# Optimization experiments

Hardware: AMD Instinct MI355X
Metric: run time of the kernel (lower is better)

## Reference

```python
import jax, jax.numpy as jnp
from jax import lax

D_MODEL = 4096
BATCH = 1
SEQ = 16384
DEPTH = 1

MIX_WIDTH = D_MODEL
POOL_WIDTH = D_MODEL // 4
POOL_WINDOWS = (2, 4, 8, 16)
POOL_GROUPS = len(POOL_WINDOWS)
POOL_GROUP_DIM = POOL_WIDTH // POOL_GROUPS
HEAD_DIM = 128
N_HEADS = (MIX_WIDTH - POOL_WIDTH) // HEAD_DIM
N_KV = 4
HPG = N_HEADS // N_KV
KV_WIDTH = N_KV * HEAD_DIM
ROT_DIM = HEAD_DIM // 4
ROPE_THETA = 500000.0
CMP_LEN = 32
CMP_STRIDE = 16
CMP_HIDDEN = 256
SLC_LEN = 64
SLC_TOPK = 16
WIN = 512
Q_BLOCK = 128
D_FF = 11008
CONV_W = 3
PLE_DIM = 256
EPS = 1e-6
NEG = -1e30
BIG = 1e9
OFF_Q = POOL_WIDTH
OFF_KV = OFF_Q + N_HEADS * HEAD_DIM
OFF_G = OFF_KV + 6 * KV_WIDTH
IN_WIDTH = OFF_G + 3 * N_HEADS


def rms_norm(x, w):
    xf = x.astype(jnp.float32)
    y = xf * lax.rsqrt(jnp.mean(xf * xf, axis=-1, keepdims=True) + EPS)
    return (y * w.astype(jnp.float32)).astype(x.dtype)


def rope_partial(x, pos):
    half = ROT_DIM // 2
    inv = ROPE_THETA ** (-jnp.arange(0, ROT_DIM, 2, dtype=jnp.float32) / ROT_DIM)
    ang = pos.astype(jnp.float32)[..., None] * inv
    cos = jnp.cos(ang)[:, :, None, :].astype(x.dtype)
    sin = jnp.sin(ang)[:, :, None, :].astype(x.dtype)
    x1 = x[..., :half]
    x2 = x[..., half:ROT_DIM]
    return jnp.concatenate([x1 * cos - x2 * sin, x2 * cos + x1 * sin, x[..., ROT_DIM:]], axis=-1)


def masked_softmax(s, mask):
    s = jnp.where(mask, s.astype(jnp.float32), NEG)
    return jax.nn.softmax(s, axis=-1) * mask.astype(jnp.float32)


def pool_mixer(u, w_pool, scale):
    B, S, _ = u.shape
    ug = u.reshape(B, S, POOL_GROUPS, POOL_GROUP_DIM).astype(jnp.float32)
    t1 = jnp.arange(1, S + 1, dtype=jnp.float32)
    outs = []
    for gi, w in enumerate(POOL_WINDOWS):
        ch = ug[:, :, gi]
        c = jnp.cumsum(ch, axis=1)
        prev = jnp.pad(c, ((0, 0), (w, 0), (0, 0)))[:, :S]
        cnt = jnp.minimum(t1, float(w))[None, :, None]
        outs.append((c - prev) / cnt - ch)
    m = jnp.stack(outs, axis=2).astype(u.dtype)
    y = jnp.einsum("bsgc,gcd->bsgd", m, w_pool).reshape(B, S, POOL_WIDTH)
    return y * scale


def compress_blocks(kv, pos_emb, w1, w2):
    B, S = kv.shape[:2]
    n_cmp = (S - CMP_LEN) // CMP_STRIDE + 1
    idx = jnp.arange(n_cmp)[:, None] * CMP_STRIDE + jnp.arange(CMP_LEN)[None, :]
    blocks = kv[:, idx] + pos_emb[None, None, :, None, :]
    blocks = blocks.transpose(0, 1, 3, 2, 4).reshape(B, n_cmp, N_KV, CMP_LEN * HEAD_DIM)
    return jax.nn.gelu(blocks @ w1) @ w2


def nsa_attention(q, k_cmp, v_cmp, k_slc, v_slc, k_win, v_win, gates):
    B, S = q.shape[:2]
    n_cmp = k_cmp.shape[1]
    n_slc = S // SLC_LEN
    topk = min(SLC_TOPK, n_slc)
    r = SLC_LEN // CMP_STRIDE
    c = CMP_LEN // CMP_STRIDE
    scale = HEAD_DIM ** -0.5
    cmp_end = jnp.arange(n_cmp) * CMP_STRIDE + CMP_LEN - 1
    kb = k_slc.reshape(B, n_slc, SLC_LEN, N_KV, HEAD_DIM).transpose(0, 3, 1, 2, 4)
    vb = v_slc.reshape(B, n_slc, SLC_LEN, N_KV, HEAD_DIM).transpose(0, 3, 1, 2, 4)
    kw = jnp.pad(k_win, ((0, 0), (WIN, 0), (0, 0), (0, 0)))
    vw = jnp.pad(v_win, ((0, 0), (WIN, 0), (0, 0), (0, 0)))
    bi = jnp.arange(B)[:, None, None, None]
    gi = jnp.arange(N_KV)[None, :, None, None]
    blk_ids = jnp.arange(n_slc)
    pad_imp = r * n_slc + 4 - n_cmp

    def block(qb):
        s0 = qb * Q_BLOCK
        t = s0 + jnp.arange(Q_BLOCK)
        qx = lax.dynamic_slice_in_dim(q, s0, Q_BLOCK, axis=1).reshape(B, Q_BLOCK, N_KV, HPG, HEAD_DIM)
        s_c = jnp.einsum("bqghd,bngd->bghqn", qx, k_cmp) * scale
        p_c = masked_softmax(s_c, cmp_end[None, :] <= t[:, None])
        o_c = jnp.einsum("bghqn,bngd->bqghd", p_c.astype(v_cmp.dtype), v_cmp)
        imp = jnp.pad(p_c.sum(axis=2), ((0, 0), (0, 0), (0, 0), (0, pad_imp)))
        imp_slc = jnp.zeros(imp.shape[:3] + (n_slc,), jnp.float32)
        for m in range(r):
            for n in range(c):
                o = m + n
                imp_slc = imp_slc + imp[..., o:o + r * n_slc:r]
        cur = (t // SLC_LEN)[:, None]
        jj = blk_ids[None, :]
        forced = (jj == 0) | (jj == cur) | (jj == cur - 1)
        sel = jnp.where(jj > cur, NEG, jnp.where(forced, BIG, imp_slc))
        _, idx = lax.top_k(sel, topk)
        ks = kb[bi, gi, idx].reshape(B, N_KV, Q_BLOCK, topk * SLC_LEN, HEAD_DIM)
        vs = vb[bi, gi, idx].reshape(B, N_KV, Q_BLOCK, topk * SLC_LEN, HEAD_DIM)
        kpos = (idx[..., None] * SLC_LEN + jnp.arange(SLC_LEN)).reshape(B, N_KV, 1, Q_BLOCK, topk * SLC_LEN)
        s_s = jnp.einsum("bqghd,bgqkd->bghqk", qx, ks) * scale
        p_s = masked_softmax(s_s, kpos <= t[None, None, None, :, None])
        o_s = jnp.einsum("bghqk,bgqkd->bqghd", p_s.astype(vs.dtype), vs)
        kband = lax.dynamic_slice_in_dim(kw, s0, WIN + Q_BLOCK, axis=1)
        vband = lax.dynamic_slice_in_dim(vw, s0, WIN + Q_BLOCK, axis=1)
        kp = s0 - WIN + jnp.arange(WIN + Q_BLOCK)
        m_w = (kp[None, :] <= t[:, None]) & (kp[None, :] > t[:, None] - WIN) & (kp[None, :] >= 0)
        s_w = jnp.einsum("bqghd,bkgd->bghqk", qx, kband) * scale
        p_w = masked_softmax(s_w, m_w)
        o_w = jnp.einsum("bghqk,bkgd->bqghd", p_w.astype(vband.dtype), vband)
        g = lax.dynamic_slice_in_dim(gates, s0, Q_BLOCK, axis=1)
        shp = (B, Q_BLOCK, N_HEADS, HEAD_DIM)
        out = (g[..., 0:1] * o_c.reshape(shp) + g[..., 1:2] * o_s.reshape(shp)
               + g[..., 2:3] * o_w.reshape(shp))
        return out.reshape(B, Q_BLOCK, N_HEADS * HEAD_DIM)

    out = lax.map(block, jnp.arange(S // Q_BLOCK))
    return out.transpose(1, 0, 2, 3).reshape(B, S, N_HEADS * HEAD_DIM)


def causal_dwconv(a, w, b):
    S = a.shape[1]
    ap = jnp.pad(a, ((0, 0), (CONV_W - 1, 0), (0, 0)))
    y = b
    for k in range(CONV_W):
        y = y + ap[:, k:k + S] * w[k]
    return y


def setup_inputs(seed: int = 0) -> dict:
    key = jax.random.key(seed)
    ks = jax.random.split(key, 32)

    def nrm(k, shape, s):
        return jax.random.normal(k, shape, jnp.float32) * s

    def gain(k, shape):
        return 1.0 + 0.02 * jax.random.normal(k, shape, jnp.float32)

    L = DEPTH
    return {
        "x": nrm(ks[0], (BATCH, SEQ, D_MODEL), 1.0),
        "p": nrm(ks[1], (DEPTH, BATCH, SEQ, PLE_DIM), 1.0),
        "positions": jnp.broadcast_to(jnp.arange(SEQ, dtype=jnp.int32)[None, :], (BATCH, SEQ)),
        "norm1_w": gain(ks[2], (L, D_MODEL)),
        "w_in": nrm(ks[3], (L, D_MODEL, IN_WIDTH), D_MODEL ** -0.5),
        "w_pool": nrm(ks[4], (L, POOL_GROUPS, POOL_GROUP_DIM, POOL_GROUP_DIM), POOL_GROUP_DIM ** -0.5),
        "pool_scale": gain(ks[5], (L, POOL_WIDTH)),
        "q_norm_w": gain(ks[6], (L, HEAD_DIM)),
        "k_norm_cmp_w": gain(ks[7], (L, HEAD_DIM)),
        "k_norm_slc_w": gain(ks[8], (L, HEAD_DIM)),
        "k_norm_win_w": gain(ks[9], (L, HEAD_DIM)),
        "cmp_pos_k": nrm(ks[10], (L, CMP_LEN, HEAD_DIM), 0.02),
        "cmp_pos_v": nrm(ks[11], (L, CMP_LEN, HEAD_DIM), 0.02),
        "cmp_k_w1": nrm(ks[12], (L, CMP_LEN * HEAD_DIM, CMP_HIDDEN), (CMP_LEN * HEAD_DIM) ** -0.5),
        "cmp_k_w2": nrm(ks[13], (L, CMP_HIDDEN, HEAD_DIM), CMP_HIDDEN ** -0.5),
        "cmp_v_w1": nrm(ks[14], (L, CMP_LEN * HEAD_DIM, CMP_HIDDEN), (CMP_LEN * HEAD_DIM) ** -0.5),
        "cmp_v_w2": nrm(ks[15], (L, CMP_HIDDEN, HEAD_DIM), CMP_HIDDEN ** -0.5),
        "w_o": nrm(ks[16], (L, MIX_WIDTH, D_MODEL), MIX_WIDTH ** -0.5),
        "norm2_w": gain(ks[17], (L, D_MODEL)),
        "w_ffn_in": nrm(ks[18], (L, D_MODEL, 2 * D_FF), D_MODEL ** -0.5),
        "conv_w": nrm(ks[19], (L, CONV_W, D_FF), CONV_W ** -0.5),
        "conv_b": nrm(ks[20], (L, D_FF), 0.01),
        "w_ffn_out": nrm(ks[21], (L, D_FF, D_MODEL), D_FF ** -0.5),
        "w_ple_proj": nrm(ks[22], (L, PLE_DIM, D_MODEL), PLE_DIM ** -0.5),
        "ple_norm_w": gain(ks[23], (L, D_MODEL)),
        "ple_gate_norm_w": gain(ks[24], (L, D_MODEL)),
        "w_ple_gate": nrm(ks[25], (L, D_MODEL, D_MODEL), D_MODEL ** -0.5),
    }


def reference(x, p, positions, norm1_w, w_in, w_pool, pool_scale, q_norm_w, k_norm_cmp_w, k_norm_slc_w,
              k_norm_win_w, cmp_pos_k, cmp_pos_v, cmp_k_w1, cmp_k_w2, cmp_v_w1, cmp_v_w2, w_o, norm2_w,
              w_ffn_in, conv_w, conv_b, w_ffn_out, w_ple_proj, ple_norm_w, ple_gate_norm_w, w_ple_gate):
    B, S, _ = x.shape
    n_cmp = (S - CMP_LEN) // CMP_STRIDE + 1
    cmp_end = jnp.arange(n_cmp) * CMP_STRIDE + CMP_LEN - 1
    pos_cmp = positions[:, cmp_end]
    h = x
    for i in range(DEPTH):
        xn = rms_norm(h, norm1_w[i])
        z = xn @ w_in[i]

        def kv(j):
            return z[..., OFF_KV + j * KV_WIDTH:OFF_KV + (j + 1) * KV_WIDTH].reshape(B, S, N_KV, HEAD_DIM)

        u = z[..., :POOL_WIDTH]
        q = z[..., OFF_Q:OFF_KV].reshape(B, S, N_HEADS, HEAD_DIM)
        q = rope_partial(rms_norm(q, q_norm_w[i]), positions)
        kc = compress_blocks(kv(0), cmp_pos_k[i], cmp_k_w1[i], cmp_k_w2[i])
        kc = rope_partial(rms_norm(kc, k_norm_cmp_w[i]), pos_cmp)
        vc = compress_blocks(kv(1), cmp_pos_v[i], cmp_v_w1[i], cmp_v_w2[i])
        k_s = rope_partial(rms_norm(kv(2), k_norm_slc_w[i]), positions)
        v_s = kv(3)
        k_w = rope_partial(rms_norm(kv(4), k_norm_win_w[i]), positions)
        v_w = kv(5)
        gates = jax.nn.sigmoid(z[..., OFF_G:].astype(jnp.float32)).astype(x.dtype).reshape(B, S, N_HEADS, 3)
        o_attn = nsa_attention(q, kc, vc, k_s, v_s, k_w, v_w, gates)
        o_pool = pool_mixer(u, w_pool[i], pool_scale[i])
        h = h + jnp.concatenate([o_pool, o_attn], axis=-1) @ w_o[i]
        hn = rms_norm(h, norm2_w[i])
        ab = hn @ w_ffn_in[i]
        a = causal_dwconv(ab[..., :D_FF], conv_w[i], conv_b[i])
        h = h + (jax.nn.silu(a) * ab[..., D_FF:]) @ w_ffn_out[i]
        e = rms_norm(p[i] @ w_ple_proj[i], ple_norm_w[i])
        g = jax.nn.sigmoid(rms_norm(h, ple_gate_norm_w[i]) @ w_ple_gate[i])
        h = h + e * g
    return h
```

## Files before the change

### kernel.hip

```cpp
#include <hip/hip_runtime.h>
#include <cstdio>
#include <cstdint>

#ifndef PROBE_DBL
#define PROBE_DBL 0
#endif
#define REP(k) _Pragma("unroll") for (int rep_ = 0; rep_ < 1 + ((PROBE_DBL >> (k)) & 1); ++rep_)
#ifndef MK_ONE_LAUNCH
#define MK_ONE_LAUNCH 1
#endif

#define LAS __attribute__((address_space(3)))
typedef unsigned short bf16_t;
typedef short bf16x8 __attribute__((ext_vector_type(8)));
typedef short s16x4 __attribute__((ext_vector_type(4)));
typedef float f32x2 __attribute__((ext_vector_type(2)));
typedef float f32x4 __attribute__((ext_vector_type(4)));
typedef float f32x16 __attribute__((ext_vector_type(16)));
typedef unsigned u32x2 __attribute__((ext_vector_type(2)));
typedef unsigned u32x4 __attribute__((ext_vector_type(4)));
typedef int i32x4 __attribute__((ext_vector_type(4)));
typedef int i32x8 __attribute__((ext_vector_type(8)));

constexpr int S_ = 16384, DM = 4096, INW = 7240, LDZ = 7424, POOLW = 1024, NH = 24, NKV = 4, HPG = 6, HD = 128;
// ... 215 lines not shown
#pragma unroll
            for (int m = 0; m < 4; ++m) { const int row = row0 + ai * HALF + m * 16; bf16_t* rowp = O + (size_t)row * ldc + col0; float s = 0.f;
#pragma unroll
                for (int bj = 0; bj < 2; ++bj) { const f32x4 v0 = acc[ai][bj][m][0], v1 = acc[ai][bj][m][1];
                    s += v0[0] * v0[0] + v0[1] * v0[1] + v0[2] * v0[2] + v0[3] * v0[3] + v1[0] * v1[0] + v1[1] * v1[1] + v1[2] * v1[2] + v1[3] * v1[3];
                    u32x4 w; w.x = cvt_pk_bf16(v0[0], v0[1]); w.y = cvt_pk_bf16(v0[2], v0[3]); w.z = cvt_pk_bf16(v1[0], v1[1]); w.w = cvt_pk_bf16(v1[2], v1[3]);
                    *(u32x4*)(rowp + bj * HALF) = w; }
                s += __shfl_xor(s, 16); s += __shfl_xor(s, 32);
                if (fq == 0) unsafeAtomicAdd(ssq + row, s); }
    }
};
struct EpiBf16Scale {
    static constexpr bool PERM = true;
    bf16_t* O; int ldc; const float* colscale;
    __device__ __forceinline__ void operator()(const f32x4 (&acc)[2][2][4][2], const Unit& u, int wr, int wc, int fr, int fq) const {
        const int row0 = u.pm * BM + wr * 64 + fr, col0 = u.pn * BM + wc * 32 + 8 * fq;
#pragma unroll
        for (int bj = 0; bj < 2; ++bj) { const f32x4 s0 = *(const f32x4*)(colscale + col0 + bj * HALF), s1 = *(const f32x4*)(colscale + col0 + bj * HALF + 4);
#pragma unroll
            for (int ai = 0; ai < 2; ++ai)
#pragma unroll
                for (int m = 0; m < 4; ++m) { bf16_t* rowp = O + (size_t)(row0 + ai * HALF + m * 16) * ldc + col0;
                    const f32x4 v0 = acc[ai][bj][m][0] * s0, v1 = acc[ai][bj][m][1] * s1;
                    u32x4 w; w.x = cvt_pk_bf16(v0[0], v0[1]); w.y = cvt_pk_bf16(v0[2], v0[3]); w.z = cvt_pk_bf16(v1[0], v1[1]); w.w = cvt_pk_bf16(v1[2], v1[3]);
                    *(u32x4*)(rowp + bj * HALF) = w; } }
    }
};
struct EpiResF32 {
    static constexpr bool PERM = false;
    const float* base; float* C; int ldc; int row_off;
    __device__ __forceinline__ void operator()(const f32x4 (&acc)[2][2][4][2], const Unit& u, int wr, int wc, int fr, int fq) const {
        const int row0 = u.pm * BM + wr * 64 + fr + row_off, col0 = u.pn * BM + wc * 32 + 4 * fq;
#pragma unroll
        for (int ai = 0; ai < 2; ++ai)
#pragma unroll
            for (int m = 0; m < 4; ++m) { const size_t off = (size_t)(row0 + ai * HALF + m * 16) * ldc + col0;
#pragma unroll
                for (int bj = 0; bj < 2; ++bj)
#pragma unroll
                    for (int n = 0; n < 2; ++n) { const f32x4 b = *(const f32x4*)(base + off + bj * HALF + n * 16); *(f32x4*)(C + off + bj * HALF + n * 16) = b + acc[ai][bj][m][n]; }
                asm volatile("" ::: "memory"); }
    }
};
template <bool FP8OUT>
struct EpiResNormT {
    static constexpr bool PERM = false;
    const float* base; float* C; bf16_t* XN; const float* nw; float* ssq; int ldc;
    __device__ __forceinline__ void operator()(const f32x4 (&acc)[2][2][4][2], const Unit& u, int wr, int wc, int fr, int fq) const {
        const int row0 = u.pm * BM + wr * 64 + fr, col0 = u.pn * BM + wc * 32 + 4 * fq;
        f32x4 wv[2][2];
#pragma unroll
        for (int bj = 0; bj < 2; ++bj)
#pragma unroll
            for (int n = 0; n < 2; ++n) wv[bj][n] = *(const f32x4*)(nw + col0 + bj * HALF + n * 16);
        f32x4 bv[2][2][2];
#pragma unroll
        for (int bj = 0; bj < 2; ++bj)
#pragma unroll
            for (int n = 0; n < 2; ++n) bv[0][bj][n] = *(const f32x4*)(base + (size_t)row0 * ldc + col0 + bj * HALF + n * 16);
#pragma unroll
        for (int rg = 0; rg < 8; ++rg) { const int ai = rg >> 2, m = rg & 3; const int row = row0 + ai * HALF + m * 16; const size_t off = (size_t)row * ldc + col0;
            if (rg < 7) { const int ai2 = (rg + 1) >> 2, m2 = (rg + 1) & 3; const size_t off2 = (size_t)(row0 + ai2 * HALF + m2 * 16) * ldc + col0;
#pragma unroll
                for (int bj = 0; bj < 2; ++bj)
#pragma unroll
                    for (int n = 0; n < 2; ++n) bv[(rg + 1) & 1][bj][n] = *(const f32x4*)(base + off2 + bj * HALF + n * 16); }
            float s = 0.f;
#pragma unroll
            for (int bj = 0; bj < 2; ++bj)
#pragma unroll
                for (int n = 0; n < 2; ++n) { const f32x4 v = bv[rg & 1][bj][n] + acc[ai][bj][m][n];
                    *(f32x4*)(C + off + bj * HALF + n * 16) = v; s += v[0] * v[0] + v[1] * v[1] + v[2] * v[2] + v[3] * v[3];
                    if (FP8OUT) { int pk = __builtin_amdgcn_cvt_pk_fp8_f32(v[0] * wv[bj][n][0], v[1] * wv[bj][n][1], 0, false); pk = __builtin_amdgcn_cvt_pk_fp8_f32(v[2] * wv[bj][n][2], v[3] * wv[bj][n][3], pk, true);
                        *(int*)((unsigned char*)XN + off + bj * HALF + n * 16) = pk; }
                    else { u32x2 o; o.x = cvt_pk_bf16(v[0] * wv[bj][n][0], v[1] * wv[bj][n][1]); o.y = cvt_pk_bf16(v[2] * wv[bj][n][2], v[3] * wv[bj][n][3]);
                        *(u32x2*)(XN + off + bj * HALF + n * 16) = o; } }
            s += __shfl_xor(s, 16); s += __shfl_xor(s, 32);
            if (fq == 0) unsafeAtomicAdd(ssq + row, s);
        }
    }
};
typedef EpiResNormT<false> EpiResNorm;
typedef EpiResNormT<true> EpiResNormF8;
struct EpiCmpGelu {
    static constexpr bool PERM = false;
    float* H; const float* bias;
    __device__ __forceinline__ void operator()(const f32x4 (&acc)[2][2][4][2], const Unit& u, int wr, int wc, int fr, int fq) const {
        const int row0 = u.pm * BM + wr * 64 + fr, col0 = wc * 32 + 4 * fq; const float* bs = bias + (u.pm >> 4) * 256;
        f32x4 bvv[2][2];
#pragma unroll
        for (int bj = 0; bj < 2; ++bj)
#pragma unroll
            for (int n = 0; n < 2; ++n) bvv[bj][n] = *(const f32x4*)(bs + col0 + bj * HALF + n * 16);
#pragma unroll
        for (int ai = 0; ai < 2; ++ai)
#pragma unroll
            for (int m = 0; m < 4; ++m) { float* rowp = H + (size_t)(row0 + ai * HALF + m * 16) * 256 + col0;
#pragma unroll
                for (int bj = 0; bj < 2; ++bj)
#pragma unroll
                    for (int n = 0; n < 2; ++n) { f32x4 v = acc[ai][bj][m][n] + bvv[bj][n];
#pragma unroll
                        for (int j = 0; j < 4; ++j) { const float xx = v[j], uu = 0.7978845608028654f * (xx + 0.044715f * xx * xx * xx); const float th = 1.0f - 2.0f / (1.0f + __expf(2.0f * uu)); v[j] = 0.5f * xx * (1.0f + th); }
                        *(f32x4*)(rowp + bj * HALF + n * 16) = v; } }
    }
};
struct EpiGate {
    static constexpr bool PERM = false;
    float* C; const bf16_t* eraw; const float* erstd; const float* pw; const float* ssq; int ldc; float ascale;
    __device__ __forceinline__ void operator()(const f32x4 (&acc)[2][2][4][2], const Unit& u, int wr, int wc, int fr, int fq) const {
        const int row0 = u.pm * BM + wr * 64 + fr, col0 = u.pn * BM + wc * 32 + 4 * fq;
        f32x4 wv[2][2];
#pragma unroll
        for (int bj = 0; bj < 2; ++bj)
#pragma unroll
            for (int n = 0; n < 2; ++n) wv[bj][n] = *(const f32x4*)(pw + col0 + bj * HALF + n * 16);
        f32x4 bv[2][2][2]; u32x2 ev[2][2][2]; float rsv[2], rgv[2];
#pragma unroll
        for (int bj = 0; bj < 2; ++bj)
#pragma unroll
            for (int n = 0; n < 2; ++n) { bv[0][bj][n] = *(const f32x4*)(C + (size_t)row0 * ldc + col0 + bj * HALF + n * 16); ev[0][bj][n] = *(const u32x2*)(eraw + (size_t)row0 * ldc + col0 + bj * HALF + n * 16); }
        rsv[0] = erstd[row0]; rgv[0] = ssq[row0];
#pragma unroll
        for (int rg = 0; rg < 8; ++rg) { const int ai = rg >> 2, m = rg & 3; const int row = row0 + ai * HALF + m * 16; const size_t off = (size_t)row * ldc + col0;
            if (rg < 7) { const int ai2 = (rg + 1) >> 2, m2 = (rg + 1) & 3; const int row2 = row0 + ai2 * HALF + m2 * 16; const size_t off2 = (size_t)row2 * ldc + col0;
#pragma unroll
                for (int bj = 0; bj < 2; ++bj)
#pragma unroll
                    for (int n = 0; n < 2; ++n) { bv[(rg + 1) & 1][bj][n] = *(const f32x4*)(C + off2 + bj * HALF + n * 16); ev[(rg + 1) & 1][bj][n] = *(const u32x2*)(eraw + off2 + bj * HALF + n * 16); }
                rsv[(rg + 1) & 1] = erstd[row2]; rgv[(rg + 1) & 1] = ssq[row2]; }
            const float rs = rsqrtf(rsv[rg & 1] * (1.0f / DM) + EPS), rg_ = rsqrtf(rgv[rg & 1] * (1.0f / DM) + EPS) * ascale;
#pragma unroll
            for (int bj = 0; bj < 2; ++bj)
#pragma unroll
                for (int n = 0; n < 2; ++n) { const f32x4 b = bv[rg & 1][bj][n]; const u32x2 e = ev[rg & 1][bj][n]; const f32x4 a = acc[ai][bj][m][n]; f32x4 o;
                    o[0] = b[0] + bf_lo(e.x) * rs * wv[bj][n][0] * sigmoidf_(a[0] * rg_); o[1] = b[1] + bf_hi(e.x) * rs * wv[bj][n][1] * sigmoidf_(a[1] * rg_);
                    o[2] = b[2] + bf_lo(e.y) * rs * wv[bj][n][2] * sigmoidf_(a[2] * rg_); o[3] = b[3] + bf_hi(e.y) * rs * wv[bj][n][3] * sigmoidf_(a[3] * rg_);
                    *(f32x4*)(C + off + bj * HALF + n * 16) = o; }
        }
    }
};
struct GFfn {
    const char* A; const char* B; unsigned lda, ldb; int nt;
    __device__ __forceinline__ const char* a_base(const Unit& u) const { return A + ((long)u.pm * 254 - 2) * (long)lda * 2; }
    __device__ __forceinline__ const char* b_base(const Unit& u) const { return B + (size_t)u.pn * 256 * ldb * 2; }
    __device__ __forceinline__ size_t kpairA() const { return 256; }
};
template <int CTRL> __device__ __forceinline__ float dpp_f(float v) { return __int_as_float(__builtin_amdgcn_update_dpp(0, __float_as_int(v), CTRL, 0xf, 0xf, false)); }
struct EpiFfn {
    static constexpr bool PERM = true;
    bf16_t* ACT; const float* cw; const float* cb; LAS float* X; const float* ssq;
    __device__ __forceinline__ void operator()(const f32x4 (&acc)[2][2][4][2], const Unit& u, int wr, int wc, int fr, int fq) const {
        const int colw = wc * 32 + 8 * fq;
        float rsv[2][4];
#pragma unroll
        for (int ai = 0; ai < 2; ++ai)
#pragma unroll
            for (int m = 0; m < 4; ++m) { const long t = (long)u.pm * 254 - 2 + ai * HALF + wr * 64 + m * 16 + fr; rsv[ai][m] = (t >= 0 && t < S_) ? rsqrtf(ssq[t] * (1.0f / DM) + EPS) : 0.f; }
        if (fr >= 14) {
#pragma unroll
            for (int ai = 0; ai < 2; ++ai)
#pragma unroll
                for (int n = 0; n < 2; ++n) *(LAS f32x4*)(X + ((2 * ai + wr) * 2 + (fr - 14)) * 128 + colw + 4 * n) = acc[ai][0][3][n] * rsv[ai][3];
        }
        asm volatile("s_waitcnt lgkmcnt(0)" ::: "memory");
        __builtin_amdgcn_s_barrier(); asm volatile("" ::: "memory");
        __builtin_amdgcn_s_barrier(); asm volatile("" ::: "memory");
        const int f0 = u.pn * 128 + colw;
        f32x4 w0[2], w1[2], w2[2], cbv[2];
#pragma unroll
        for (int n = 0; n < 2; ++n) { w0[n] = *(const f32x4*)(cw + f0 + 4 * n); w1[n] = *(const f32x4*)(cw + DFF + f0 + 4 * n); w2[n] = *(const f32x4*)(cw + 2 * DFF + f0 + 4 * n); cbv[n] = *(const f32x4*)(cb + f0 + 4 * n); }
#pragma unroll
        for (int ai = 0; ai < 2; ++ai) {
            f32x4 pv[2];
            const int pseg = 2 * ai + wr - 1;
#pragma unroll
            for (int n = 0; n < 2; ++n) { pv[n] = (f32x4){0.f, 0.f, 0.f, 0.f}; if (pseg >= 0 && fr >= 14) pv[n] = *(const LAS f32x4*)(X + (pseg * 2 + (fr - 14)) * 128 + colw + 4 * n); }
#pragma unroll
            for (int m = 0; m < 4; ++m) {
                const int r = ai * HALF + wr * 64 + m * 16 + fr; const long t = (long)u.pm * 254 - 2 + r;
                unsigned ow[4];
#pragma unroll
                for (int n = 0; n < 2; ++n) {
                    const f32x4 cur = acc[ai][0][m][n] * rsv[ai][m], up = acc[ai][1][m][n] * rsv[ai][m]; f32x4 o;
#pragma unroll
                    for (int i = 0; i < 4; ++i) {
                        const float c1 = dpp_f<0x121>(cur[i]), p1 = dpp_f<0x121>(pv[n][i]), c2 = dpp_f<0x122>(cur[i]), p2 = dpp_f<0x122>(pv[n][i]);
                        const float x1 = fr >= 1 ? c1 : p1, x2 = fr >= 2 ? c2 : p2;
                        const float y = cbv[n][i] + w0[n][i] * x2 + w1[n][i] * x1 + w2[n][i] * cur[i];
                        o[i] = y * sigmoidf_(y) * up[i];
                    }
                    ow[2 * n] = cvt_pk_bf16(o[0], o[1]); ow[2 * n + 1] = cvt_pk_bf16(o[2], o[3]);
                    pv[n] = cur;
                }
                if (r >= 2 && t < S_) *(u32x4*)(ACT + (size_t)t * DFF + f0) = (u32x4){ow[0], ow[1], ow[2], ow[3]};
            }
        }
    }
};

template <class GD, class Epi, bool F8 = false>
__device__ __forceinline__ void gemm_phase(LAS unsigned char* lds, const GD g, const StaticOrder& S, const Epi& E) {
    const int tid = threadIdx.x, wid = __builtin_amdgcn_readfirstlane(tid >> 6), lane = tid & 63, wr = wid >> 2, wc = wid & 3, fr = lane & 15, fq = lane >> 4;
    const int nt = g.nt;
    unsigned voffA[2], voffB[2];
#pragma unroll
    for (int i = 0; i < 2; ++i) { int R, C; stage_rc(tid * 16 + i * 8192, R, C); const int Rb = Epi::PERM ? ((R & ~31) + perm32(R & 31)) : R;
        voffA[i] = (unsigned)(R * g.lda + C) * 2u; voffB[i] = (unsigned)(Rb * g.ldb + C) * 2u; }
    const size_t kpA = g.kpairA();
    const size_t hstepA = (size_t)HALF * g.lda * 2, hstepB = (size_t)HALF * g.ldb * 2;
    const unsigned ldsw = (unsigned)wid * 1024u;
    const int aoff = lds_byte(wr * 64 + fr, fq * 8), boff = lds_byte(wc * 32 + fr, fq * 8);
#define PG8_SA(b, h) (((b) * 2 + (h)) * HTB)
#define PG8_SB(b, h) ((4 + (b) * 2 + (h)) * HTB)
#define PG8_STAGE(bufoff, gbase, voff) do { _Pragma("unroll") for (int _i = 0; _i < 2; ++_i) \
        __builtin_amdgcn_global_load_lds((const unsigned*)((const char*)(gbase) + (voff)[_i]), (LAS unsigned*)(lds + (bufoff) + ldsw + _i * 8192), 16, 0, 0); } while (0)
#define PG8_LDA(dst, b, h) do { if constexpr (F8) { _Pragma("unroll") for (int m = 0; m < 4; ++m) { const i32x4 lo_ = *(const LAS i32x4*)(lds + PG8_SA(b, h) + aoff + m * 2048), hi_ = *(const LAS i32x4*)(lds + PG8_SA(b, h) + aoff + m * 2048 + 1024); \
            dst##8[m] = __builtin_shufflevector(lo_, hi_, 0, 1, 2, 3, 4, 5, 6, 7); } } \
        else { _Pragma("unroll") for (int m = 0; m < 4; ++m) _Pragma("unroll") for (int k = 0; k < 2; ++k) dst[m][k] = *(const LAS bf16x8*)(lds + PG8_SA(b, h) + aoff + m * 2048 + k * 1024); } } while (0)
#define PG8_LDB(dst, b, h) do { if constexpr (F8) { _Pragma("unroll") for (int n = 0; n < 2; ++n) { const i32x4 lo_ = *(const LAS i32x4*)(lds + PG8_SB(b, h) + boff + n * 2048), hi_ = *(const LAS i32x4*)(lds + PG8_SB(b, h) + boff + n * 2048 + 1024); \
            dst##8[n] = __builtin_shufflevector(lo_, hi_, 0, 1, 2, 3, 4, 5, 6, 7); } } \
        else { _Pragma("unroll") for (int n = 0; n < 2; ++n) _Pragma("unroll") for (int k = 0; k < 2; ++k) dst[n][k] = *(const LAS bf16x8*)(lds + PG8_SB(b, h) + boff + n * 2048 + k * 1024); } } while (0)
#define PG8_MMA(ai, bj, At, Bt) do { __builtin_amdgcn_s_setprio(1); \
        if constexpr (F8) { _Pragma("unroll") for (int m = 0; m < 4; ++m) _Pragma("unroll") for (int n = 0; n < 2; ++n) \
            asm volatile("v_mfma_scale_f32_16x16x128_f8f6f4 %0, %1, %2, %0, %3, %3 op_sel_hi:[0,0,0]" : "+v"(acc[ai][bj][m][n]) : "v"(Bt##8[n]), "v"(At##8[m]), "v"(one_scale)); } \
        else { _Pragma("unroll") for (int m = 0; m < 4; ++m) _Pragma("unroll") for (int n = 0; n < 2; ++n) _Pragma("unroll") for (int k = 0; k < 2; ++k) \
            acc[ai][bj][m][n] = __builtin_amdgcn_mfma_f32_16x16x32_bf16(Bt[n][k], At[m][k], acc[ai][bj][m][n], 0, 0, 0); } \
        __builtin_amdgcn_s_setprio(0); } while (0)
#define PG8_WAIT_V(n) asm volatile("s_waitcnt vmcnt(" #n ")" ::: "memory")
#define PG8_WAIT_L(n) asm volatile("s_waitcnt lgkmcnt(" #n ")" ::: "memory")
#define PG8_BAR __builtin_amdgcn_s_barrier()
#define PG8_SCHED __builtin_amdgcn_sched_barrier(0)
    Unit cur, nxt; int ui = 0;
    if (!S.next(0, cur)) return;
    f32x4 acc[2][2][4][2];
#pragma unroll
    for (int a = 0; a < 2; ++a)
#pragma unroll
        for (int b = 0; b < 2; ++b)
#pragma unroll
            for (int m = 0; m < 4; ++m)
#pragma unroll
                for (int n = 0; n < 2; ++n) acc[a][b][m][n] = (f32x4){0.f, 0.f, 0.f, 0.f};
    bf16x8 At[4][2], B0[2][2], B1[2][2];
    i32x8 At8[4], B08[2], B18[2];
    (void)At; (void)B0; (void)B1; (void)At8; (void)B08; (void)B18;
    int one_scale = 0x7F7F7F7F; (void)one_scale;
    const char* cA = g.a_base(cur); const char* cB = g.b_base(cur);
    PG8_STAGE(PG8_SB(0, 0), cB, voffB); PG8_STAGE(PG8_SA(0, 0), cA, voffA); PG8_STAGE(PG8_SB(0, 1), cB + hstepB, voffB); PG8_STAGE(PG8_SA(0, 1), cA + hstepA, voffA);
    if (wr == 1) PG8_BAR;
    PG8_WAIT_V(4); PG8_BAR;
    PG8_STAGE(PG8_SB(1, 0), cB + 128, voffB); PG8_STAGE(PG8_SA(1, 0), cA + 128, voffA); PG8_STAGE(PG8_SB(1, 1), cB + hstepB + 128, voffB);
    PG8_WAIT_V(6); PG8_BAR;
    for (;;) {
        const bool has_next = S.next(ui + 1, nxt);
        const char* nA = has_next ? g.a_base(nxt) : cA; const char* nB = has_next ? g.b_base(nxt) : cB;
        for (int t = 0; t < nt; t += 2) {
            const bool last = (t == nt - 2);
            const char* a0 = cA + (size_t)(t >> 1) * kpA;
            const char* a1 = a0 + 128;
            const char* a2 = last ? nA : a0 + kpA; const char* b2 = last ? nB : cB + (size_t)(t + 2) * 128;
            const char* a3 = a2 + 128; const char* b3 = b2 + 128;
            PG8_LDB(B0, 0, 0); PG8_SCHED; PG8_LDA(At, 0, 0); PG8_STAGE(PG8_SA(1, 1), a1 + hstepA, voffA);
            PG8_WAIT_L(8); PG8_BAR; PG8_WAIT_L(0); PG8_MMA(0, 0, At, B0); PG8_BAR; PG8_SCHED;
            PG8_LDB(B1, 0, 1); PG8_STAGE(PG8_SB(0, 0), b2, voffB);
            PG8_BAR; PG8_WAIT_L(0); PG8_MMA(0, 1, At, B1); PG8_BAR;
            PG8_LDA(At, 0, 1); PG8_STAGE(PG8_SA(0, 0), a2, voffA);
            PG8_BAR; PG8_WAIT_L(0); PG8_MMA(1, 0, At, B0); PG8_BAR; PG8_SCHED;
            PG8_STAGE(PG8_SB(0, 1), b2 + hstepB, voffB);
            PG8_WAIT_V(6); PG8_BAR; PG8_MMA(1, 1, At, B1); PG8_BAR;
            PG8_LDB(B0, 1, 0); PG8_SCHED; PG8_LDA(At, 1, 0); PG8_STAGE(PG8_SA(0, 1), a2 + hstepA, voffA);
            PG8_WAIT_L(8); PG8_BAR; PG8_WAIT_L(0); PG8_MMA(0, 0, At, B0); PG8_BAR; PG8_SCHED;
            PG8_LDB(B1, 1, 1); PG8_STAGE(PG8_SB(1, 0), b3, voffB);
            PG8_BAR; PG8_WAIT_L(0); PG8_MMA(0, 1, At, B1); PG8_BAR;
            PG8_LDA(At, 1, 1); PG8_STAGE(PG8_SA(1, 0), a3, voffA);
            PG8_BAR; PG8_WAIT_L(0); PG8_MMA(1, 0, At, B0); PG8_BAR; PG8_SCHED;
            PG8_STAGE(PG8_SB(1, 1), b3 + hstepB, voffB);
            PG8_WAIT_V(6); PG8_BAR; PG8_MMA(1, 1, At, B1); PG8_BAR;
        }
        if constexpr (F8) asm volatile("s_nop 15\n\ts_nop 15\n\ts_nop 15" ::: "memory");
        E(acc, cur, wr, wc, fr, fq);
        if (!has_next) break;
#pragma unroll
        for (int a = 0; a < 2; ++a)
#pragma unroll
            for (int b = 0; b < 2; ++b)
#pragma unroll
                for (int m = 0; m < 4; ++m)
#pragma unroll
                    for (int n = 0; n < 2; ++n) acc[a][b][m][n] = (f32x4){0.f, 0.f, 0.f, 0.f};
        cur = nxt; cA = nA; cB = nB; ++ui;
    }
    PG8_WAIT_V(0);
    if (wr == 0) PG8_BAR;
    PG8_BAR;
#undef PG8_SA
#undef PG8_SB
#undef PG8_STAGE
#undef PG8_LDA
#undef PG8_LDB
#undef PG8_MMA
#undef PG8_WAIT_V
#undef PG8_WAIT_L
#undef PG8_BAR
#undef PG8_SCHED
}
}

namespace att {
constexpr int KVBLK = 64;
constexpr int SHM_V = KVBLK * HD * 2, SHM_K = KVBLK * HD * 2, SHM_ATTN = 2 * SHM_V + 2 * SHM_K + NWAVES * 64 * 4;
#define KSWZ(row, colB) ((row) * 256 + ((colB) ^ (((row) & 7) << 4)))
#define SBAR() __builtin_amdgcn_sched_barrier(0)
__device__ __forceinline__ int crow(int r, int hi) { return (r & 3) + 8 * (r >> 2) + 4 * hi; }
__device__ __forceinline__ void qkt(f32x16& p0, f32x16& p1, const char* Ks, const bf16x8* qr, int r32, int hi) {
    p0 = f32x16{}; p1 = f32x16{};
    bf16x8 ka[2], kb[2];
    { const int cb = (hi * 8) * 2; ka[0] = *reinterpret_cast<const bf16x8*>(Ks + KSWZ(r32, cb)); kb[0] = *reinterpret_cast<const bf16x8*>(Ks + KSWZ(32 + r32, cb)); }
#pragma unroll
    for (int d0 = 0; d0 < 8; ++d0) {
        if (d0 < 7) { const int cb = ((d0 + 1) * 16 + hi * 8) * 2;
            ka[(d0 + 1) & 1] = *reinterpret_cast<const bf16x8*>(Ks + KSWZ(r32, cb)); kb[(d0 + 1) & 1] = *reinterpret_cast<const bf16x8*>(Ks + KSWZ(32 + r32, cb)); }
        SBAR();
        p0 = __builtin_amdgcn_mfma_f32_32x32x16_bf16(ka[d0 & 1], qr[d0], p0, 0, 0, 0);
        p1 = __builtin_amdgcn_mfma_f32_32x32x16_bf16(kb[d0 & 1], qr[d0], p1, 0, 0, 0);
        SBAR();
    }
}
__device__ __forceinline__ int v_st(int k, int c) { const int kk = (k & ~0xC) | ((k & 4) << 1) | ((k & 8) >> 1); return ((kk >> 3) * 4 + (c >> 5)) * 512 + ((kk & 7) * 32 + (c & 31)) * 2; }
__device__ __forceinline__ int v_rd_base(int lane) { return ((lane & 3) << 3) | (((lane >> 2) & 3) << 6) | (((lane >> 4) & 1) << 5) | (((lane >> 5) & 1) << 8); }
constexpr int v_rd_off(int d0, int ks, int half) { return d0 * 512 + ks * 4096 + half * 2048; }
__device__ __forceinline__ s16x4 tr_read(int vb, int off) { return __builtin_amdgcn_ds_read_tr16_b64_v4i16((LAS s16x4*)(unsigned long)(unsigned)(vb + off)); }
__device__ __forceinline__ void pv_d0(f32x16* o, int vb, bf16x8 pa0, bf16x8 pa1, bf16x8 pa2, bf16x8 pa3) {
    s16x4 L[2][4], H[2][4];
#pragma unroll
    for (int d0 = 0; d0 < 4; ++d0) { L[0][d0] = tr_read(vb, v_rd_off(d0, 0, 0)); H[0][d0] = tr_read(vb, v_rd_off(d0, 0, 1)); }
#pragma unroll
    for (int ks = 0; ks < 4; ++ks) {
        if (ks < 3) {
#pragma unroll
            for (int d0 = 0; d0 < 4; ++d0) { L[(ks + 1) & 1][d0] = tr_read(vb, v_rd_off(d0, ks + 1, 0)); H[(ks + 1) & 1][d0] = tr_read(vb, v_rd_off(d0, ks + 1, 1)); }
        }
        const bf16x8 pa = ks == 0 ? pa0 : (ks == 1 ? pa1 : (ks == 2 ? pa2 : pa3));
#pragma unroll
// ... 414 lines not shown
#pragma unroll
            for (int i = 0; i < 16; ++i) s[i] = 0.f;
            float cur[16];
            for (int i = 0; i < cnt; ++i) { const u32x4 a = *(const u32x4*)(W.Z + (size_t)(t - i) * LDZ + c0), b = *(const u32x4*)(W.Z + (size_t)(t - i) * LDZ + c0 + 8);
                const float e[16] = {bf_lo(a.x), bf_hi(a.x), bf_lo(a.y), bf_hi(a.y), bf_lo(a.z), bf_hi(a.z), bf_lo(a.w), bf_hi(a.w), bf_lo(b.x), bf_hi(b.x), bf_lo(b.y), bf_hi(b.y), bf_lo(b.z), bf_hi(b.z), bf_lo(b.w), bf_hi(b.w)};
#pragma unroll
                for (int q = 0; q < 16; ++q) { s[q] += e[q]; if (i == 0) cur[q] = e[q]; } }
            const float rc = 1.0f / (float)cnt;
            u32x4 o0, o1;
            o0.x = cvt_pk_bf16(s[0] * rc - cur[0], s[1] * rc - cur[1]); o0.y = cvt_pk_bf16(s[2] * rc - cur[2], s[3] * rc - cur[3]);
            o0.z = cvt_pk_bf16(s[4] * rc - cur[4], s[5] * rc - cur[5]); o0.w = cvt_pk_bf16(s[6] * rc - cur[6], s[7] * rc - cur[7]);
            o1.x = cvt_pk_bf16(s[8] * rc - cur[8], s[9] * rc - cur[9]); o1.y = cvt_pk_bf16(s[10] * rc - cur[10], s[11] * rc - cur[11]);
            o1.z = cvt_pk_bf16(s[12] * rc - cur[12], s[13] * rc - cur[13]); o1.w = cvt_pk_bf16(s[14] * rc - cur[14], s[15] * rc - cur[15]);
            *(u32x4*)(W.M + (size_t)t * POOLW + c0) = o0; *(u32x4*)(W.M + (size_t)t * POOLW + c0 + 8) = o1;
        }
#pragma unroll
        for (int v = 0; v < 32; ++v) { const int col = v < 24 ? OFF_Q + v * HD : (v < 28 ? OFF_KV + 2 * 512 + (v - 24) * HD : OFF_KV + 4 * 512 + (v - 28) * HD);
            *((unsigned*)(zr + col) + lane) = uv[v]; }

    }
}

__device__ __forceinline__ void phase_cmpfin(const Params& P, const Ptrs& W) {
    const int tid = threadIdx.x, lane = tid & 63, gw = blockIdx.x * NWAVES + (tid >> 6), nw = gridDim.x * NWAVES;
    const f32x2 wk = *(const f32x2*)(P.k_norm_cmp_w + 2 * lane);
    for (int task = gw; task < 8192; task += nw) {
        const int tk = __builtin_amdgcn_readfirstlane(task);
        const int which = tk >> 12, g = (tk >> 10) & 3, n = tk & 1023;
        bf16_t* dst = (which ? W.VC : W.KC) + ((size_t)g * 1024 + n) * HD;
        if (n == 1023) { ((unsigned*)dst)[lane] = 0u; continue; }
        const float* h = W.H1 + (size_t)tk * 256; const float* w2 = which ? P.cmp_v_w2 : P.cmp_k_w2;
        float a0 = 0.f, a1 = 0.f;
        for (int j = 0; j < 256; ++j) { const float hj = h[j]; const f32x2 wv = *(const f32x2*)(w2 + j * HD + 2 * lane); a0 += hj * wv[0]; a1 += hj * wv[1]; }
        if (which == 0) {
            const float ss = wave_sum(a0 * a0 + a1 * a1); const float rstd = rsqrtf(ss * (1.0f / HD) + EPS);
            a0 = a0 * rstd * wk[0]; a1 = a1 * rstd * wk[1];
            const int tp = 16 * n + 31; const float p0 = __shfl_xor(a0, 8), p1 = __shfl_xor(a1, 8);
            if (lane < 16) { const int i0 = (2 * lane) & 15; const float cs0 = W.COS[tp * 16 + i0], cs1 = W.COS[tp * 16 + i0 + 1], sn0 = W.SIN[tp * 16 + i0], sn1 = W.SIN[tp * 16 + i0 + 1];
                if (lane < 8) { a0 = a0 * cs0 - p0 * sn0; a1 = a1 * cs1 - p1 * sn1; } else { a0 = a0 * cs0 + p0 * sn0; a1 = a1 * cs1 + p1 * sn1; } }
        }
        ((unsigned*)dst)[lane] = cvt_pk_bf16(a0, a1);
    }
}

__device__ __forceinline__ void phase_erstd(const Ptrs& W) {
    const int tid = threadIdx.x, lane = tid & 63, gw = blockIdx.x * NWAVES + (tid >> 6), nw = gridDim.x * NWAVES;
    u32x4 a[8], an[8];
    if (gw < S_) { const u32x4* sp = (const u32x4*)(W.ERAW + (size_t)gw * DM);
#pragma unroll
        for (int i = 0; i < 8; ++i) a[i] = sp[lane + 64 * i]; }
    for (int row = gw; row < S_; row += nw) {
        const int nr = row + nw < S_ ? row + nw : row;
        { const u32x4* sp = (const u32x4*)(W.ERAW + (size_t)nr * DM);
#pragma unroll
          for (int i = 0; i < 8; ++i) an[i] = sp[lane + 64 * i]; }
        float ss = 0.f;
#pragma unroll
        for (int i = 0; i < 8; ++i) {
            const float e0 = bf_lo(a[i].x), e1 = bf_hi(a[i].x), e2 = bf_lo(a[i].y), e3 = bf_hi(a[i].y), e4 = bf_lo(a[i].z), e5 = bf_hi(a[i].z), e6 = bf_lo(a[i].w), e7 = bf_hi(a[i].w);
            ss += e0 * e0 + e1 * e1 + e2 * e2 + e3 * e3 + e4 * e4 + e5 * e5 + e6 * e6 + e7 * e7; }
        ss = wave_sum(ss);
        if (lane == 0) W.ERSTD[row] = rsqrtf(ss * (1.0f / DM) + EPS);
#pragma unroll
        for (int i = 0; i < 8; ++i) a[i] = an[i];
    }
}

constexpr int N_PHASES = 11;
__device__ __forceinline__ Params kargs() {
#if defined(__HIP_DEVICE_COMPILE__)
    unsigned long long p = (unsigned long long)__builtin_amdgcn_kernarg_segment_ptr();
    asm volatile("" : "+s"(p));
    return *(const __attribute__((address_space(4))) Params*)p;
#else
    return Params{};
#endif
}
__device__ __forceinline__ Ptrs mkptrs(unsigned char* ws) {
    Ptrs W;
    W.Win = (bf16_t*)(ws + WS_WIN); W.Wo = (bf16_t*)(ws + WS_WO); W.Wfi = (bf16_t*)(ws + WS_WFI); W.Wfo = (bf16_t*)(ws + WS_WFO); W.Wg = (bf16_t*)(ws + WS_WG);
    W.Wple = (bf16_t*)(ws + WS_WPLE); W.Wpool = (bf16_t*)(ws + WS_WPOOL); W.Wc1k = (bf16_t*)(ws + WS_WC1K); W.Wc1v = (bf16_t*)(ws + WS_WC1V);
    W.XN = (bf16_t*)(ws + WS_XN); W.PB = (bf16_t*)(ws + WS_PB); W.Z = (bf16_t*)(ws + WS_Z); W.M = (bf16_t*)(ws + WS_M); W.KC = (bf16_t*)(ws + WS_KC); W.VC = (bf16_t*)(ws + WS_VC);
    W.MIX = (bf16_t*)(ws + WS_MIX); W.ACT = (bf16_t*)(ws + WS_ACT); W.ERAW = (bf16_t*)(ws + WS_ERAW);
    W.COS = (float*)(ws + WS_COS); W.SIN = (float*)(ws + WS_SIN); W.TAB = (float*)(ws + WS_TAB); W.G = (float*)(ws + WS_G); W.H1 = (float*)(ws + WS_H1); W.L = (float*)(ws + WS_L);
    W.OACC = (float*)(ws + WS_OACC); W.IMPP = (float*)(ws + WS_IMPP); W.IMPF = (float*)(ws + WS_IMPF); W.ERSTD = (float*)(ws + WS_ERSTD); W.BM = (unsigned*)(ws + WS_BM);
    return W;
}
__global__ void __launch_bounds__(NTHREADS, 2) fwd(Params Punused) {
    extern __shared__ __attribute__((aligned(16))) unsigned char lds_raw[];
    LAS unsigned char* lds = (LAS unsigned char*)lds_raw;
    const int tid = threadIdx.x;
    const int G = gridDim.x, bid = blockIdx.x;
    const int gw = bid * NWAVES + (tid >> 6), nw = G * NWAVES;

    if (tid < 16) ((LAS unsigned*)(lds + LDS_MISC))[tid] = 0u;
    __syncthreads();
    int lo, hi; XcdBarrier bar;
    { const Params P = kargs(); lo = P.ph_lo; hi = P.ph_hi;
      bar.bar = (unsigned*)(P.ws + WS_CTL); bar.x = 0; bar.st = (volatile LAS unsigned*)(lds + LDS_MISC);
      if (hi - lo > 1) bar = xcd_barrier_post((unsigned*)(P.ws + WS_CTL), (volatile LAS unsigned*)(lds + LDS_MISC)); }
#ifdef PH_MASK
#define IN(k) (((PH_MASK >> (k)) & 1) && lo <= (k) && (k) < hi)
#else
#define IN(k) (lo <= (k) && (k) < hi)
#endif
#define SEAM(k) do { if (IN(k) && IN((k) + 1)) xcd_barrier(bar); } while (0)
#define PHASE_VARS const Params P = kargs(); const Ptrs W = mkptrs(P.ws); (void)W;
#define ATT_ARGS att::AttnArgs AA{W.Z, W.KC, W.VC, W.G, W.L, W.OACC, W.MIX, W.BM, W.TAB};

    if (IN(0)) { PHASE_VARS REP(0) { phase_prologue(P, W, lds); } SEAM(0); }
    if (IN(1)) {
        PHASE_VARS
        { pg8::GStd g{(const char*)W.XN, (const char*)W.Win, DM, DM, DM / 64}; pg8::StaticOrder S; S.init(S_ / 256, POOLW / 256, G, bid);
          pg8::EpiBf16 E{W.Z, LDZ}; pg8::gemm_phase(lds, g, S, E); }
        { pg8::GStd g{(const char*)(P.ws + WS_XN8), (const char*)(P.ws + WS_WIN8), DM / 2, DM / 2, DM / 128}; pg8::StaticOrder S; S.init(S_ / 256, (OFF_G - POOLW) / 256, G, bid);
          pg8::EpiBf16S E{W.Z + POOLW, LDZ, 1.0f / WG8_SCALE}; pg8::gemm_phase<pg8::GStd, pg8::EpiBf16S, true>(lds, g, S, E); }
        SEAM(1);
    }
    if (IN(2)) {
        PHASE_VARS
        if (G > 64) {
            if (bid < 32) { pg8::GCmp g{(const char*)W.Z, (const char*)W.Wc1k, (const char*)W.Wc1v, 16 * LDZ, 4096, 64}; pg8::StaticOrder S; S.init(32, 1, 32, bid);
                pg8::EpiCmpGelu E{W.H1, W.TAB}; pg8::gemm_phase(lds, g, S, E); }
            else if (bid < 96) {
                pg8::GStd g{(const char*)W.XN, (const char*)(W.Win + (size_t)OFF_G * DM), DM, DM, DM / 64}; pg8::StaticOrder S; S.init(S_ / 256, 1, 64, bid - 32);
                pg8::EpiBf16 E{W.Z + OFF_G, LDZ}; pg8::gemm_phase(lds, g, S, E); }
            else phase_postz(P, W, (bid - 96) * NWAVES + (tid >> 6), (G - 96) * NWAVES);
        } else {
            { pg8::GStd g{(const char*)W.XN, (const char*)(W.Win + (size_t)OFF_G * DM), DM, DM, DM / 64}; pg8::StaticOrder S; S.init(S_ / 256, 1, G, bid);
              pg8::EpiBf16 E{W.Z + OFF_G, LDZ}; pg8::gemm_phase(lds, g, S, E); }
            { pg8::GCmp g{(const char*)W.Z, (const char*)W.Wc1k, (const char*)W.Wc1v, 16 * LDZ, 4096, 64}; pg8::StaticOrder S; S.init(32, 1, G, bid);
              pg8::EpiCmpGelu E{W.H1, W.TAB}; pg8::gemm_phase(lds, g, S, E); }
            phase_postz(P, W, gw, nw);
        }
        SEAM(2);
    }
    if (IN(3)) {
        PHASE_VARS
        for (size_t i = (size_t)bid * NTHREADS + tid; i < (size_t)S_ * NGATE; i += (size_t)G * NTHREADS) { const int t = (int)(i / NGATE), c = (int)(i % NGATE); W.G[i] = sigmoidf_(bf2f(W.Z[(size_t)t * LDZ + OFF_G + c])); }
        phase_cmpfin(P, W);
        { pg8::GPool g{(const char*)W.M, (const char*)W.Wpool, POOLW, 256, 4}; pg8::StaticOrder S; S.init(S_ / 256, 4, G, bid);
          pg8::EpiBf16Scale E{W.MIX, DM, P.pool_scale}; pg8::gemm_phase(lds, g, S, E); }
        SEAM(3);
    }
    if (IN(4)) {
        PHASE_VARS ATT_ARGS
        REP(4)
        for (int base = 0, rnd = 0; base < 1536; base += G, ++rnd) {
            int qt, g, hp;
            if (G == 256) { const int x = bid & 7, r = bid >> 3, qp = (rnd / 3) ? 63 - r : r; if (rnd >= 6) break; g = x & 3; qt = 2 * qp + (x >> 2); hp = rnd % 3; }
            else { const int Lu = base + ((rnd & 1) ? G - 1 - bid : bid); if (Lu >= 1536) continue; qt = Lu / 12; const int rem = Lu % 12; g = rem / 3; hp = rem % 3; }
            att::attn_unit<att::MODE_CMP>(AA, (LAS char*)lds, qt, g, hp);
            asm volatile("s_waitcnt vmcnt(0)" ::: "memory");
            att::attn_unit<att::MODE_WIN>(AA, (LAS char*)lds, qt, g, hp); }
        SEAM(4);
    }
    if (IN(5)) {
        PHASE_VARS ATT_ARGS
        for (int k = gw, r = 0; k < 4096; k += nw, ++r) { const int hiT = (r + 1) * nw < 4096 ? (r + 1) * nw : 4096;
            const int task = (r & 1) ? hiT - 1 - (k - r * nw) : k;
            att::imp_task(AA, W.IMPP, W.IMPF, task >> 2, task & 3);
            asm volatile("s_waitcnt vmcnt(0)" ::: "memory");
            { const int tb = (task >> 2) * 16, gg = task & 3; f32x4 pp, ff, pn, fn;
              att::topk_load(W.IMPP, W.IMPF, tb, gg, pp, ff);
              for (int q = 0; q < 16; ++q) { att::topk_load(W.IMPP, W.IMPF, tb + (q < 15 ? q + 1 : q), gg, pn, fn); att::topk_task(pp, ff, W.BM, tb + q, gg); pp = pn; ff = fn; } } }
        SEAM(5);
    }
    if (IN(6)) {
        PHASE_VARS ATT_ARGS
        REP(6)
        for (int base = 0, rnd = 0; base < 1640 + G; base += G, ++rnd) {
            int ut, g;
            if (G == 256) { const int x = bid & 7, r = bid >> 3, k = rnd * 32 + ((rnd & 1) ? 31 - r : r); if (k >= 205) break; g = x & 3; ut = 409 - (2 * k + (x >> 2)); }
            else { const int Lu = base + ((rnd & 1) ? G - 1 - bid : bid); if (Lu >= 1640) continue; ut = 409 - Lu / 4; g = Lu % 4; }
            att::attn_unit<att::MODE_SLC>(AA, (LAS char*)lds, ut, g, 0); }
        SEAM(6);
    }
    if (IN(7)) {
        PHASE_VARS
        { pg8::GStd g{(const char*)W.MIX, (const char*)W.Wo, DM, DM, DM / 64}; pg8::StaticOrder S; S.init(S_ / 256, DM / 256, G, bid);
          pg8::EpiResNorm E{P.x, P.out, W.XN, P.norm2_w, (float*)(P.ws + WS_SSQ1), DM}; pg8::gemm_phase(lds, g, S, E); }
        { pg8::GStd g{(const char*)W.PB, (const char*)W.Wple, PLE, PLE, PLE / 64}; pg8::StaticOrder S; S.init(S_ / 256, DM / 256, G, bid);
          pg8::EpiBf16Ssq E{W.ERAW, DM, (float*)(P.ws + WS_SSQ3)}; pg8::gemm_phase(lds, g, S, E); }
        SEAM(7);
    }
    if (IN(8)) {
        PHASE_VARS
        pg8::GFfn g{(const char*)W.XN, (const char*)W.Wfi, DM, DM, DM / 64}; pg8::StaticOrder S; S.init(65, DFF / 128, G, bid);
        pg8::EpiFfn E{W.ACT, P.conv_w, P.conv_b, (LAS float*)(lds + LDS_XCH), (const float*)(P.ws + WS_SSQ1)}; REP(8) { pg8::gemm_phase(lds, g, S, E); } SEAM(8);
    }
    if (IN(9)) {
        PHASE_VARS
        pg8::GStd g{(const char*)W.ACT, (const char*)W.Wfo, DFF, DFF, DFF / 64}; pg8::StaticOrder S; S.init(S_ / 256, DM / 256, G, bid);
        pg8::EpiResNormF8 E{P.out, P.out, W.XN, P.ple_gate_norm_w, (float*)(P.ws + WS_SSQ2), DM}; pg8::gemm_phase(lds, g, S, E); SEAM(9);
    }
    if (IN(10)) {
        PHASE_VARS
        pg8::GStd g{(const char*)W.XN, (const char*)W.Wg, DM / 2, DM / 2, DM / 128}; pg8::StaticOrder S; S.init(S_ / 256, DM / 256, G, bid);
        pg8::EpiGate E{P.out, W.ERAW, (const float*)(P.ws + WS_SSQ3), P.ple_norm_w, (const float*)(P.ws + WS_SSQ2), DM, 1.0f / WG8_SCALE};
        pg8::gemm_phase<pg8::GStd, pg8::EpiGate, true>(lds, g, S, E);
    }
#undef IN
#undef SEAM
}

extern "C" void kernel_launch(void* const* d_in, const int* in_sizes, int n_in, void* d_out, int out_size, void* d_ws, size_t ws_size, hipStream_t stream) {
    static int grid = 0;
    if (grid == 0) {
        if (n_in != 27 || in_sizes[0] != S_ * DM || out_size != S_ * DM || ws_size < WS_NEED) {
            fprintf(stderr, "kernel_launch: unexpected shapes (n_in %d, in0 %d, out %d, ws %zu < %zu); nothing launched\n", n_in, n_in > 0 ? in_sizes[0] : -1, out_size, ws_size, (size_t)WS_NEED); grid = -1; return; }
        int dev = 0, cus = 0, per_cu = 0;
        if (hipGetDevice(&dev) != hipSuccess || hipDeviceGetAttribute(&cus, hipDeviceAttributeMultiprocessorCount, dev) != hipSuccess) { grid = -1; return; }
        if (hipFuncSetAttribute((const void*)fwd, hipFuncAttributeMaxDynamicSharedMemorySize, LDS_BYTES) != hipSuccess) { fprintf(stderr, "kernel_launch: hipFuncSetAttribute failed\n"); grid = -1; return; }
        if (hipOccupancyMaxActiveBlocksPerMultiprocessor(&per_cu, (const void*)fwd, NTHREADS, LDS_BYTES) != hipSuccess || per_cu < 1) { fprintf(stderr, "kernel_launch: occupancy query says %d\n", per_cu); (void)hipGetLastError(); }
        grid = cus > 256 ? 256 : cus;
    }
    if (grid < 0) return;
    (void)hipMemsetAsync((char*)d_ws + WS_CTL, 0, CTL_BYTES, stream);
    Params P{};
    const float** fp = (const float**)&P;
    P.x = (const float*)d_in[0]; P.p = (const float*)d_in[1]; P.positions = (const int*)d_in[2]; P.norm1_w = (const float*)d_in[3]; P.w_in = (const float*)d_in[4];
    P.w_pool = (const float*)d_in[5]; P.pool_scale = (const float*)d_in[6]; P.q_norm_w = (const float*)d_in[7]; P.k_norm_cmp_w = (const float*)d_in[8];
    P.k_norm_slc_w = (const float*)d_in[9]; P.k_norm_win_w = (const float*)d_in[10]; P.cmp_pos_k = (const float*)d_in[11]; P.cmp_pos_v = (const float*)d_in[12];
    P.cmp_k_w1 = (const float*)d_in[13]; P.cmp_k_w2 = (const float*)d_in[14]; P.cmp_v_w1 = (const float*)d_in[15]; P.cmp_v_w2 = (const float*)d_in[16];
    P.w_o = (const float*)d_in[17]; P.norm2_w = (const float*)d_in[18]; P.w_ffn_in = (const float*)d_in[19]; P.conv_w = (const float*)d_in[20]; P.conv_b = (const float*)d_in[21];
    P.w_ffn_out = (const float*)d_in[22]; P.w_ple_proj = (const float*)d_in[23]; P.ple_norm_w = (const float*)d_in[24]; P.ple_gate_norm_w = (const float*)d_in[25]; P.w_ple_gate = (const float*)d_in[26];
    (void)fp;
    P.out = (float*)d_out; P.ws = (unsigned char*)d_ws;
#if MK_ONE_LAUNCH
    P.ph_lo = 0; P.ph_hi = N_PHASES;
    hipLaunchKernelGGL(fwd, dim3(grid), dim3(NTHREADS), LDS_BYTES, stream, P);
#else
    for (int ph = 0; ph < N_PHASES; ++ph) { P.ph_lo = ph; P.ph_hi = ph + 1; hipLaunchKernelGGL(fwd, dim3(grid), dim3(NTHREADS), LDS_BYTES, stream, P); }
#endif
    const hipError_t le = hipPeekAtLastError();
    if (le != hipSuccess) fprintf(stderr, "kernel_launch: launch failed: %s\n", hipGetErrorName(le));
}
```

Baseline: 7.393 ms.

## Fuse importance/top-k selection into attention phase and hoist FFN epilogue loads

When the grid has 256 blocks, each block computes block-importance and top-k selection for its query tile and group right after the last head-pair of the compressed and window attention units. This removes the separate phase 5 loop and the grid seam between phases 4 and 5. In the FFN epilogue, the conv weight and bias loads and the ssq loads are issued before the LDS barriers, and the DPP shift selection is restructured to a single DPP per element with vectorized math. The fusion relies on each unit's compressed-attention outputs being complete before importance is computed, and it adds work at the tail of the attention phase that could cause load imbalance.

Result: no change. 7.366 ms (-0.4%).

```diff
diff --git a/kernel.hip b/kernel.hip
--- a/kernel.hip
+++ b/kernel.hip
@@ -391,11 +391,19 @@
     bf16_t* ACT; const float* cw; const float* cb; LAS float* X; const float* ssq;
     __device__ __forceinline__ void operator()(const f32x4 (&acc)[2][2][4][2], const Unit& u, int wr, int wc, int fr, int fq) const {
         const int colw = wc * 32 + 8 * fq;
+        const int f0 = u.pn * 128 + colw;
+        f32x4 w0[2], w1[2], w2[2], cbv[2];
+#pragma unroll
+        for (int n = 0; n < 2; ++n) { w0[n] = *(const f32x4*)(cw + f0 + 4 * n); w1[n] = *(const f32x4*)(cw + DFF + f0 + 4 * n); w2[n] = *(const f32x4*)(cw + 2 * DFF + f0 + 4 * n); cbv[n] = *(const f32x4*)(cb + f0 + 4 * n); }
         float rsv[2][4];
 #pragma unroll
         for (int ai = 0; ai < 2; ++ai)
 #pragma unroll
-            for (int m = 0; m < 4; ++m) { const long t = (long)u.pm * 254 - 2 + ai * HALF + wr * 64 + m * 16 + fr; rsv[ai][m] = (t >= 0 && t < S_) ? rsqrtf(ssq[t] * (1.0f / DM) + EPS) : 0.f; }
+            for (int m = 0; m < 4; ++m) { const long t = (long)u.pm * 254 - 2 + ai * HALF + wr * 64 + m * 16 + fr; rsv[ai][m] = (t >= 0 && t < S_) ? ssq[t] : 0.f; }
+#pragma unroll
+        for (int ai = 0; ai < 2; ++ai)
+#pragma unroll
+            for (int m = 0; m < 4; ++m) { const long t = (long)u.pm * 254 - 2 + ai * HALF + wr * 64 + m * 16 + fr; rsv[ai][m] = (t >= 0 && t < S_) ? rsqrtf(rsv[ai][m] * (1.0f / DM) + EPS) : 0.f; }
         if (fr >= 14) {
 #pragma unroll
             for (int ai = 0; ai < 2; ++ai)
@@ -405,10 +413,7 @@
         asm volatile("s_waitcnt lgkmcnt(0)" ::: "memory");
         __builtin_amdgcn_s_barrier(); asm volatile("" ::: "memory");
         __builtin_amdgcn_s_barrier(); asm volatile("" ::: "memory");
-        const int f0 = u.pn * 128 + colw;
-        f32x4 w0[2], w1[2], w2[2], cbv[2];
-#pragma unroll
-        for (int n = 0; n < 2; ++n) { w0[n] = *(const f32x4*)(cw + f0 + 4 * n); w1[n] = *(const f32x4*)(cw + DFF + f0 + 4 * n); w2[n] = *(const f32x4*)(cw + 2 * DFF + f0 + 4 * n); cbv[n] = *(const f32x4*)(cb + f0 + 4 * n); }
+        const bool sel1 = fr == 15, sel2 = fr >= 14;
 #pragma unroll
         for (int ai = 0; ai < 2; ++ai) {
             f32x4 pv[2];
@@ -421,14 +426,15 @@
                 unsigned ow[4];
 #pragma unroll
                 for (int n = 0; n < 2; ++n) {
-                    const f32x4 cur = acc[ai][0][m][n] * rsv[ai][m], up = acc[ai][1][m][n] * rsv[ai][m]; f32x4 o;
-#pragma unroll
-                    for (int i = 0; i < 4; ++i) {
-                        const float c1 = dpp_f<0x121>(cur[i]), p1 = dpp_f<0x121>(pv[n][i]), c2 = dpp_f<0x122>(cur[i]), p2 = dpp_f<0x122>(pv[n][i]);
-                        const float x1 = fr >= 1 ? c1 : p1, x2 = fr >= 2 ? c2 : p2;
-                        const float y = cbv[n][i] + w0[n][i] * x2 + w1[n][i] * x1 + w2[n][i] * cur[i];
-                        o[i] = y * sigmoidf_(y) * up[i];
-                    }
+                    const f32x4 cur = acc[ai][0][m][n] * rsv[ai][m], up = acc[ai][1][m][n] * rsv[ai][m];
+                    f32x4 x1, x2;
+#pragma unroll
+                    for (int i = 0; i < 4; ++i) { x1[i] = dpp_f<0x121>(sel1 ? pv[n][i] : cur[i]); x2[i] = dpp_f<0x122>(sel2 ? pv[n][i] : cur[i]); }
+                    const f32x4 y = cbv[n] + w0[n] * x2 + w1[n] * x1 + w2[n] * cur;
+                    f32x4 sg;
+#pragma unroll
+                    for (int i = 0; i < 4; ++i) sg[i] = sigmoidf_(y[i]);
+                    const f32x4 o = y * sg * up;
                     ow[2 * n] = cvt_pk_bf16(o[0], o[1]); ow[2 * n + 1] = cvt_pk_bf16(o[2], o[3]);
                     pv[n] = cur;
                 }
@@ -1149,11 +1155,19 @@
             else { const int Lu = base + ((rnd & 1) ? G - 1 - bid : bid); if (Lu >= 1536) continue; qt = Lu / 12; const int rem = Lu % 12; g = rem / 3; hp = rem % 3; }
             att::attn_unit<att::MODE_CMP>(AA, (LAS char*)lds, qt, g, hp);
             asm volatile("s_waitcnt vmcnt(0)" ::: "memory");
-            att::attn_unit<att::MODE_WIN>(AA, (LAS char*)lds, qt, g, hp); }
-        SEAM(4);
+            att::attn_unit<att::MODE_WIN>(AA, (LAS char*)lds, qt, g, hp);
+            if (G == 256 && hp == 2) {
+                asm volatile("s_waitcnt vmcnt(0)" ::: "memory");
+                const int tqi = qt * 8 + (tid >> 6);
+                att::imp_task(AA, W.IMPP, W.IMPF, tqi, g);
+                asm volatile("s_waitcnt vmcnt(0)" ::: "memory");
+                f32x4 pp, ff, pn, fn; att::topk_load(W.IMPP, W.IMPF, tqi * 16, g, pp, ff);
+                for (int q = 0; q < 16; ++q) { att::topk_load(W.IMPP, W.IMPF, tqi * 16 + (q < 15 ? q + 1 : q), g, pn, fn); att::topk_task(pp, ff, W.BM, tqi * 16 + q, g); pp = pn; ff = fn; } } }
+        if (G != 256) SEAM(4);
     }
     if (IN(5)) {
         PHASE_VARS ATT_ARGS
+        if (G != 256)
         for (int k = gw, r = 0; k < 4096; k += nw, ++r) { const int hiT = (r + 1) * nw < 4096 ? (r + 1) * nw : 4096;
             const int task = (r & 1) ? hiT - 1 - (k - r * nw) : k;
             att::imp_task(AA, W.IMPP, W.IMPF, task >> 2, task & 3);
```
